# Kernel tuning notes

Measured on AMD Instinct MI355X. Metric: run time of the kernel, lower is better.

## Reference

```python
import math
import jax, jax.numpy as jnp
from jax import lax

D_MODEL = 1024
BATCH = 32
SEQ = 256
DEPTH = 2
DEC_BATCH = 2
DEC_SEQ = 2048
PAST_LEN = 512

GRID_W = 64
N_AH_LAYERS = (DEPTH + 1) // 2
N_ML_LAYERS = DEPTH // 2
A_HEADS = 4
A_KV_HEADS = 2
A_GROUP = A_HEADS // A_KV_HEADS
A_HEAD_DIM = 128
A_Q = A_HEADS * A_HEAD_DIM
A_KV = A_KV_HEADS * A_HEAD_DIM
Q_BLOCK = 128
ROPE_THETA = 10000.0
HY_CH = D_MODEL // 2
HY_BANDS = 8
HY_EMB = 1 + 2 * HY_BANDS
HY_W = 64
HY_TARGET = 1e-2
HY_FAST_PCT = 0.3
HY_SLOW_PCT = 1.5
HY_MAX_DECAY = math.log(HY_TARGET) / HY_FAST_PCT
HY_MIN_DECAY = math.log(HY_TARGET) / HY_SLOW_PCT
AH_IN = A_Q + 2 * A_KV + 3 * HY_CH
AH_OUT = A_Q + HY_CH
ML_HEADS = 8
ML_HEAD_DIM = D_MODEL // ML_HEADS
ML_W = ML_HEADS * ML_HEAD_DIM
ML_IN = 4 * ML_W + 4 * ML_HEADS
ML_CHUNK = 64
D_FF = 2816
NORM_EPS = 1e-6
NEG_BIG = -1e30


def rms_norm(x, g):
    xf = x.astype(jnp.float32)
    y = xf * lax.rsqrt(jnp.mean(xf * xf, axis=-1, keepdims=True) + NORM_EPS)
    return (y * g.astype(jnp.float32)).astype(x.dtype)


def modulate(x, g, shift, scale):
    return rms_norm(x, g) * (1.0 + scale) + shift


def dwconv3(x, w, b):
    L = x.shape[1]
    xp = jnp.pad(x, ((0, 0), (1, 1), (0, 0)))
    return xp[:, :L] * w[0] + xp[:, 1:L + 1] * w[1] + xp[:, 2:] * w[2] + b


def axial_rope(L):
    rows = L // GRID_W
    row = jnp.repeat(jnp.arange(rows, dtype=jnp.float32), GRID_W)
    col = jnp.tile(jnp.arange(GRID_W, dtype=jnp.float32), rows)
    n_freq = A_HEAD_DIM // 4
    inv = ROPE_THETA ** (-jnp.arange(n_freq, dtype=jnp.float32) / n_freq)
    ang = jnp.concatenate([row[:, None] * inv, col[:, None] * inv], axis=-1)
    return jnp.cos(ang), jnp.sin(ang)


def apply_rope(x, cos, sin):
    half = x.shape[-1] // 2
    xf = x.astype(jnp.float32)
    x1, x2 = xf[..., :half], xf[..., half:]
    c, s = cos[None, :, None, :], sin[None, :, None, :]
    return jnp.concatenate([x1 * c - x2 * s, x1 * s + x2 * c], axis=-1).astype(x.dtype)


def block_attention(q, k, v):
    B, Lq = q.shape[0], q.shape[1]
    nb = Lq // Q_BLOCK
    qb = q.astype(jnp.float32).reshape(B, nb, Q_BLOCK, A_KV_HEADS, A_GROUP, A_HEAD_DIM)
    qb = jnp.moveaxis(qb, 1, 0)
    kf, vf = k.astype(jnp.float32), v.astype(jnp.float32)
    scale = A_HEAD_DIM ** -0.5

    def one_block(qi):
        s = jnp.einsum('bqkgd,bskd->bkgqs', qi, kf) * scale
        p = jax.nn.softmax(s, axis=-1)
        return jnp.einsum('bkgqs,bskd->bqkgd', p, vf)

    o = lax.map(one_block, qb)
    return jnp.moveaxis(o, 0, 1).reshape(B, Lq, A_Q).astype(q.dtype)


def hyena_filters(L, w1, b1, w2, b2, w3, b3, sin_freq):
    t = jnp.linspace(0.0, 1.0, L, dtype=jnp.float32)
    bands = jnp.arange(1, HY_BANDS + 1, dtype=jnp.float32)
    ang = 2.0 * jnp.pi * t[:, None] * bands
    z = jnp.concatenate([t[:, None], jnp.cos(ang), jnp.sin(ang)], axis=-1)
    h = jnp.sin(sin_freq[0] * (z @ w1 + b1))
    h = jnp.sin(sin_freq[1] * (h @ w2 + b2))
    filt = (h @ w3 + b3).astype(jnp.float32)
    deltas = jnp.abs(jnp.linspace(HY_MIN_DECAY, HY_MAX_DECAY, HY_CH, dtype=jnp.float32))
    window = jnp.exp(-t[:, None] * deltas)
    filt = filt.reshape(L, 2, HY_CH) * window[:, None, :]
    return filt[:, 0], filt[:, 1]


def long_conv(v, h):
    L = v.shape[1]
    n = 2 * L
    V = jnp.fft.rfft(v, n=n, axis=1)
    Hf = jnp.fft.rfft(h, n=n, axis=0)
    return jnp.fft.irfft(V * Hf[None], n=n, axis=1)[:, :L]


def hyena_mixer(u, conv_w, conv_b, w1, b1, w2, b2, w3, b3, sin_freq, skip):
    L = u.shape[1]
    uc = dwconv3(u, conv_w, conv_b)
    x0, x1, v = uc[..., :HY_CH], uc[..., HY_CH:2 * HY_CH], uc[..., 2 * HY_CH:]
    v = (v * x1).astype(jnp.float32)
    h_f, h_b = hyena_filters(L, w1, b1, w2, b2, w3, b3, sin_freq)
    y = long_conv(v, h_f) + jnp.flip(long_conv(jnp.flip(v, axis=1), h_b), axis=1) + skip * v
    return (y * x0).astype(u.dtype)


def attn_hyena_mixer(x, lat, w_in, w_out, q_norm, k_norm, hy):
    B, L, _ = x.shape
    proj = x @ w_in
    q = rms_norm(proj[..., :A_Q].reshape(B, L, A_HEADS, A_HEAD_DIM), q_norm)
    k = rms_norm(proj[..., A_Q:A_Q + A_KV].reshape(B, L, A_KV_HEADS, A_HEAD_DIM), k_norm)
    v = proj[..., A_Q + A_KV:A_Q + 2 * A_KV].reshape(B, L, A_KV_HEADS, A_HEAD_DIM)
    u = proj[..., A_Q + 2 * A_KV:]
    if lat is None:
        k_all, v_all = k, v
    else:
        (cos, sin), ctx_k, ctx_v = lat
        q = apply_rope(q, cos, sin)
        k_all = jnp.concatenate([apply_rope(k, cos, sin), ctx_k.astype(k.dtype)], axis=1)
        v_all = jnp.concatenate([v, ctx_v.astype(v.dtype)], axis=1)
    attn = block_attention(q, k_all, v_all)
    hyo = hyena_mixer(u, *hy)
    out = jnp.concatenate([attn, hyo], axis=-1) @ w_out
    return out, k, v


def mlstm_chunked(q, k, v, ig, fg, C0, n0, m0):
    B, H, L, dh = q.shape
    nc = L // ML_CHUNK

    def chunks(a):
        return jnp.moveaxis(a.reshape(B, H, nc, ML_CHUNK, *a.shape[3:]), 2, 0)

    lower = jnp.tril(jnp.ones((ML_CHUNK, ML_CHUNK), dtype=bool))

    def step(carry, inp):
        C, n, m = carry
        qc, kc, vc, ic, lfc = inp
        b = jnp.cumsum(lfc, axis=-1)
        dmat = jnp.where(lower, b[..., :, None] - b[..., None, :] + ic[..., None, :], NEG_BIG)
        inter = b + m[..., None]
        mt = jnp.maximum(inter, jnp.max(dmat, axis=-1))
        w_intra = jnp.exp(dmat - mt[..., None])
        w_inter = jnp.exp(inter - mt)
        s = jnp.einsum('bhtd,bhsd->bhts', qc, kc) * w_intra
        num = w_inter[..., None] * jnp.einsum('bhvk,bhtk->bhtv', C, qc) + jnp.einsum('bhts,bhsv->bhtv', s, vc)
        den = w_inter * jnp.einsum('bhk,bhtk->bht', n, qc) + jnp.sum(s, axis=-1)
        h = num / jnp.maximum(jnp.abs(den), jnp.exp(-mt))[..., None]
        m_new = mt[..., -1]
        w_state = jnp.exp(b[..., -1] + m - m_new)
        w_tok = jnp.exp(b[..., -1:] - b + ic - m_new[..., None])
        C_new = w_state[..., None, None] * C + jnp.einsum('bhs,bhsv,bhsk->bhvk', w_tok, vc, kc)
        n_new = w_state[..., None] * n + jnp.einsum('bhs,bhsk->bhk', w_tok, kc)
        return (C_new, n_new, m_new), h

    (C, n, m), h = lax.scan(step, (C0, n0, m0),
                            (chunks(q), chunks(k), chunks(v), chunks(ig), chunks(jax.nn.log_sigmoid(fg))))
    h = jnp.moveaxis(h, 0, 2).reshape(B, H, L, dh)
    return h, (C, n, m)


def mlstm_mixer(x, C0, n0, m0, w_in, b_gates, conv_w, conv_b, head_norm, w_out):
    B, L, _ = x.shape
    proj = x @ w_in
    qk = jax.nn.silu(dwconv3(proj[..., :2 * ML_W], conv_w, conv_b))
    v = proj[..., 2 * ML_W:3 * ML_W]
    o = proj[..., 3 * ML_W:4 * ML_W]
    gates = (proj[..., 4 * ML_W:] + b_gates).astype(jnp.float32)
    gates = gates.reshape(B, L, 4, ML_HEADS).transpose(2, 0, 3, 1)

    def heads(a):
        return a.reshape(B, L, ML_HEADS, ML_HEAD_DIM).transpose(0, 2, 1, 3).astype(jnp.float32)

    q = heads(qk[..., :ML_W])
    k = heads(qk[..., ML_W:]) * (ML_HEAD_DIM ** -0.5)
    vh = heads(v)
    C0, n0, m0 = C0.astype(jnp.float32), n0.astype(jnp.float32), m0.astype(jnp.float32)
    h_f, (Cf, nf, mf) = mlstm_chunked(q, k, vh, gates[0], gates[2], C0[:, 0], n0[:, 0], m0[:, 0])

    def rev(a):
        return jnp.flip(a, axis=2)

    h_b, (Cb, nb, mb) = mlstm_chunked(rev(q), rev(k), rev(vh), rev(gates[1]), rev(gates[3]),
                                      C0[:, 1], n0[:, 1], m0[:, 1])
    h = (h_f + rev(h_b)).transpose(0, 2, 1, 3)
    h = rms_norm(h, head_norm.reshape(ML_HEADS, ML_HEAD_DIM)).reshape(B, L, ML_W).astype(x.dtype)
    out = (h * jax.nn.sigmoid(o)) @ w_out
    state = (jnp.stack([Cf, Cb], axis=1), jnp.stack([nf, nb], axis=1), jnp.stack([mf, mb], axis=1))
    return out, state


def conv_ffn(x, w_up, conv_w, conv_b, w_down):
    h = dwconv3(x @ w_up, conv_w, conv_b)
    return (jax.nn.gelu(h[..., :D_FF], approximate=False) * h[..., D_FF:]) @ w_down


def setup_inputs(seed: int = 0) -> dict:
    key = jax.random.key(seed)
    keys = iter(jax.random.split(key, 64))

    def nrm(shape, scale):
        return scale * jax.random.normal(next(keys), shape, jnp.float32)

    def gain(shape):
        return 1.0 + nrm(shape, 0.05)

    LA, LM = N_AH_LAYERS, N_ML_LAYERS
    inp = {}
    inp['x_prompt'] = nrm((BATCH, SEQ, D_MODEL), 1.0)
    inp['x_sample'] = nrm((DEC_BATCH, DEC_SEQ, D_MODEL), 1.0)
    inp['cache_attn_k'] = nrm((DEC_BATCH, LA, PAST_LEN, A_KV_HEADS, A_HEAD_DIM), 1.0)
    inp['cache_attn_v'] = nrm((DEC_BATCH, LA, PAST_LEN, A_KV_HEADS, A_HEAD_DIM), 1.0)
    inp['state_mlstm_C'] = nrm((DEC_BATCH, LM, 2, ML_HEADS, ML_HEAD_DIM, ML_HEAD_DIM), 0.3)
    inp['state_mlstm_n'] = nrm((DEC_BATCH, LM, 2, ML_HEADS, ML_HEAD_DIM), 0.3)
    inp['state_mlstm_m'] = jax.random.uniform(next(keys), (DEC_BATCH, LM, 2, ML_HEADS), jnp.float32, 0.0, 3.0)
    inp['c'] = nrm((DEC_BATCH, D_MODEL), 1.0)
    inp['c_ctx'] = nrm((D_MODEL,), 1.0)
    inp['w_mod'] = nrm((DEPTH, D_MODEL, 6 * D_MODEL), 0.5 * D_MODEL ** -0.5)
    inp['b_mod'] = nrm((DEPTH, 6 * D_MODEL), 0.1)
    inp['norm_mix_pre'] = gain((DEPTH, D_MODEL))
    inp['norm_mix_post'] = gain((DEPTH, D_MODEL))
    inp['norm_ffn_pre'] = gain((DEPTH, D_MODEL))
    inp['norm_ffn_post'] = gain((DEPTH, D_MODEL))
# ... rest of the reference not shown
```

## Files before the change

kernel.hip:

```cpp
#include <hip/hip_runtime.h>
#include <hip/hip_cooperative_groups.h>
#include <cstdio>
#include <cstdint>
namespace cg = cooperative_groups;

typedef unsigned short bf16_t;
typedef short bf16x8 __attribute__((ext_vector_type(8)));
typedef short s16x4 __attribute__((ext_vector_type(4)));
typedef float f32x4 __attribute__((ext_vector_type(4)));
typedef float f32x8 __attribute__((ext_vector_type(8)));
typedef float f32x16 __attribute__((ext_vector_type(16)));
typedef unsigned u32x4 __attribute__((ext_vector_type(4)));
typedef unsigned u32x2 __attribute__((ext_vector_type(2)));

constexpr int T_TOK = 12288, TPR = 8192;
constexpr int LDS_BYTES = 131072;
constexpr int NPH = 21;

constexpr size_t OFF_WIN0 = 0, OFF_WOUT0 = 5242880, OFF_WUP0 = 7340032, OFF_WUP1 = 18874368, OFF_WDN0 = 30408704,
                 OFF_WDN1 = 36175872, OFF_WIN1 = 41943040, OFF_WOUT1 = 50855936, OFF_MOD = 52953088, OFF_P = 53100544,
                 OFF_G = 191512576, WS_END = 260718592;
constexpr size_t P_QA = 62914560, P_KA = 75497472, P_VA = 82313216, P_X0 = 89128960;
constexpr size_t P_GT = 100663296, P_A2 = 102236160;
constexpr size_t G_VV = 25165824, G_HB = 25165824;
// ... 79 lines not shown
      a0[0] += s0 * w.x; a0[1] += s0 * w.y; a0[2] += s0 * w.z; a0[3] += s0 * w.w;
      a1[0] += s1 * w.x; a1[1] += s1 * w.y; a1[2] += s1 * w.z; a1[3] += s1 * w.w;
      a2[0] += s2 * w.x; a2[1] += s2 * w.y; a2[2] += s2 * w.z; a2[3] += s2 * w.w;
    }
    __syncthreads();
#pragma unroll
    for (int j = 0; j < 4; ++j) {
      red[kg * 192 + 0 * 64 + cl * 4 + j] = a0[j];
      red[kg * 192 + 1 * 64 + cl * 4 + j] = a1[j];
      red[kg * 192 + 2 * 64 + cl * 4 + j] = a2[j];
    }
    __syncthreads();
    if (tid < 192) {
      float s = 0.f;
#pragma unroll 8
      for (int q = 0; q < 32; ++q) s += red[q * 192 + tid];
      int g = tid / 64, col = cb + (tid % 64);
      modv[(l * 3 + g) * 6144 + col] = s + bmod[l * 6144 + col];
    }
  }
  __syncthreads();
}

__device__ __forceinline__ void filt_phase(const int wv, const Params& p, const int zq, float* F256, float* F2048) {
  const int tidx = ltid(wv);
  extern __shared__ __attribute__((aligned(16))) char shm_raw[];
  float* z = (float*)shm_raw;
  float* h1 = z + 256;
  float* h2 = h1 + 512;
  const int tid = tidx;
  const float *w1 = p.in[zq + 25], *b1 = p.in[zq + 26], *w2 = p.in[zq + 27], *b2 = p.in[zq + 28], *w3 = p.in[zq + 29], *b3 = p.in[zq + 30], *sf = p.in[zq + 31], *skip = p.in[zq + 32];
  const float DMAX = -15.350567286626973f, DMIN = -3.0701134573253946f;
  for (int item = blockIdx.x; item < 288; item += gridDim.x) {
    const int L = item < 32 ? 256 : 2048; const int i0 = item < 32 ? item * 8 : (item - 32) * 8;
    float* F = item < 32 ? F256 : F2048;
    __syncthreads();
    if (tid < 136) {
      const int q = tid / 17, f = tid % 17;
      const float t = (float)(i0 + q) / (float)(L - 1);
      float v;
      if (f == 0) v = t;
      else if (f <= 8) v = cosf(6.283185307179586f * t * (float)f);
      else v = sinf(6.283185307179586f * t * (float)(f - 8));
      z[q * 32 + f] = v;
    }
    __syncthreads();
    { const int q = tid >> 6, u = tid & 63; float a = b1[u];
#pragma unroll 1
      for (int jj = 0; jj < 17; ++jj) a += z[q * 32 + jj] * w1[jj * 64 + u];
      h1[q * 64 + u] = sinf(sf[u] * a); }
    __syncthreads();
    { const int q = tid >> 6, u = tid & 63; float a = b2[u];
#pragma unroll 8
      for (int jj = 0; jj < 64; ++jj) a += h1[q * 64 + jj] * w2[jj * 64 + u];
      h2[q * 64 + u] = sinf(sf[64 + u] * a); }
    __syncthreads();
    {
      const int ch = tid;
      float af[8], ab[8];
#pragma unroll
      for (int q = 0; q < 8; ++q) { af[q] = b3[ch]; ab[q] = b3[512 + ch]; }
#pragma unroll 4
      for (int jj = 0; jj < 64; ++jj) {
        const float wa = w3[jj * 1024 + ch], wb = w3[jj * 1024 + 512 + ch];
#pragma unroll
        for (int q = 0; q < 8; ++q) { const float hh = h2[q * 64 + jj]; af[q] += hh * wa; ab[q] += hh * wb; }
      }
      const float delta = fabsf(DMIN + (DMAX - DMIN) * ((float)ch / 511.f));
#pragma unroll
      for (int q = 0; q < 8; ++q) {
        const int i = i0 + q;
        const float t = (float)i / (float)(L - 1);
        const float win = expf(-t * delta);
        const float sfw = af[q] * win, sbw = ab[q] * win;
        if (i == 0) F[(long)(L - 1) * 512 + ch] = sfw + sbw + skip[ch];
        else { F[(long)(L - 1 + i) * 512 + ch] = sfw; F[(long)(L - 1 - i) * 512 + ch] = sbw; }
      }
    }
  }
  __syncthreads();
}

template <bool FROM_IN, bool HAS_R, bool HAS_A>
__device__ __forceinline__ void row_phase(const int wv, const Params& p, const int zq, const float* __restrict__ R, const float* __restrict__ postg,
                                          const float* __restrict__ modg, int gate_m, float* X,
                                          const float* __restrict__ preg, const float* __restrict__ mods, int shift_m, bf16_t* __restrict__ A) {
  const int tidx = ltid(wv);
  const int wid = wv, lane = tidx & 63;
  for (int row = blockIdx.x * 8 + wid; row < T_TOK; row += gridDim.x * 8) {
    const int g = row < TPR ? 0 : 1 + (row - TPR) / 2048;
    const float* mg = modg + g * 6144;
    const float* ms = mods + g * 6144;
    const float* xin = FROM_IN ? (row < TPR ? p.in[zq + 0] + (long)row * 1024 : p.in[zq + 1] + (long)(row - TPR) * 1024) : (const float*)X + (long)row * 1024;
    float4 x[4];
#pragma unroll
    for (int j = 0; j < 4; ++j) x[j] = *(const float4*)(xin + j * 256 + lane * 4);
    if (HAS_R) {
      float4 r[4]; float ss = 0.f;
#pragma unroll
      for (int j = 0; j < 4; ++j) { r[j] = *(const float4*)(R + (long)row * 1024 + j * 256 + lane * 4); ss += r[j].x * r[j].x + r[j].y * r[j].y + r[j].z * r[j].z + r[j].w * r[j].w; }
      ss = wave_sum(ss); const float rs = rsqrtf(ss * (1.f / 1024.f) + 1e-6f);
#pragma unroll
      for (int j = 0; j < 4; ++j) {
        float4 pg = *(const float4*)(postg + j * 256 + lane * 4);
        float4 gt = *(const float4*)(mg + gate_m * 1024 + j * 256 + lane * 4);
        x[j].x += gt.x * (r[j].x * rs * pg.x); x[j].y += gt.y * (r[j].y * rs * pg.y);
        x[j].z += gt.z * (r[j].z * rs * pg.z); x[j].w += gt.w * (r[j].w * rs * pg.w);
        *(float4*)(X + (long)row * 1024 + j * 256 + lane * 4) = x[j];
      }
    }
    if (HAS_A) {
      float ss = 0.f;
#pragma unroll
      for (int j = 0; j < 4; ++j) ss += x[j].x * x[j].x + x[j].y * x[j].y + x[j].z * x[j].z + x[j].w * x[j].w;
      ss = wave_sum(ss); const float rs = rsqrtf(ss * (1.f / 1024.f) + 1e-6f);
#pragma unroll
      for (int j = 0; j < 4; ++j) {
        float4 pg = *(const float4*)(preg + j * 256 + lane * 4);
        float4 sh = *(const float4*)(ms + shift_m * 1024 + j * 256 + lane * 4);
        float4 sc = *(const float4*)(ms + (shift_m + 1) * 1024 + j * 256 + lane * 4);
        float y0 = x[j].x * rs * pg.x * (1.f + sc.x) + sh.x, y1 = x[j].y * rs * pg.y * (1.f + sc.y) + sh.y;
        float y2 = x[j].z * rs * pg.z * (1.f + sc.z) + sh.z, y3 = x[j].w * rs * pg.w * (1.f + sc.w) + sh.w;
        u32x2 w = {cvtpk(y0, y1), cvtpk(y2, y3)};
        *(u32x2*)(A + (long)row * 1024 + j * 256 + lane * 4) = w;
      }
    }
  }
}

constexpr int BM = 256, BK = 64, HALF = 128, WGM = 8, HT = HALF * BK;
__device__ __forceinline__ int lds_byte(int r, int c) {
  int st = (r >> 4) * 2 + (c >> 5), rr = r & 15, cc = c & 31, ob = rr * 64 + cc * 2;
  return st * 1024 + (ob ^ (((ob >> 9) & 1) << 5));
}
__device__ __forceinline__ void stage_rc(int b, int& R, int& C) {
  int st = b / 1024, sb = b % 1024, swz = sb ^ (((sb >> 9) & 1) << 5);
  R = (st >> 1) * 16 + swz / 64; C = (st & 1) * 32 + (swz % 64) / 2;
}

template <int MODE, int LDC>
__device__ __forceinline__ void gemm_phase(const int wv, const bf16_t* __restrict__ A, const bf16_t* __restrict__ Bt, int N, int K,
                                           void* Cout, float* GT) {
  const int tidx = ltid(wv);
  extern __shared__ __attribute__((aligned(16))) char shm_raw[];
  bf16_t* shm = (bf16_t*)shm_raw;
#define SA(b, h) (shm + ((b) * 2 + (h)) * HT)
#define SB(b, h) (shm + (4 + (b) * 2 + (h)) * HT)
#define STAGE(P, BASE, br, kt) do { const bf16_t* _gb = (BASE) + ((long)(br) * K + (long)(kt) * BK); \
    __builtin_amdgcn_global_load_lds((const unsigned*)(_gb + soff0), (unsigned*)((char*)(P) + sl0), 16, 0, 0); \
    __builtin_amdgcn_global_load_lds((const unsigned*)(_gb + soff1), (unsigned*)((char*)(P) + sl0 + 8192), 16, 0, 0); } while (0)
#define LDA(dst, b, h) _Pragma("unroll") for (int m = 0; m < 4; ++m) _Pragma("unroll") for (int k = 0; k < 2; ++k) \
    dst[m][k] = *reinterpret_cast<const bf16x8*>((char*)SA(b, h) + lds_byte(wr * 64 + m * 16 + fr, k * 32 + fq * 8))
#define LDB(dst, b, h) _Pragma("unroll") for (int n = 0; n < 2; ++n) _Pragma("unroll") for (int k = 0; k < 2; ++k) \
    dst[n][k] = *reinterpret_cast<const bf16x8*>((char*)SB(b, h) + lds_byte(wc * 32 + n * 16 + fr, k * 32 + fq * 8))
#define MMA(ai, bj, At, Bt_) do { __builtin_amdgcn_s_setprio(1); \
    _Pragma("unroll") for (int m = 0; m < 4; ++m) _Pragma("unroll") for (int n = 0; n < 2; ++n) _Pragma("unroll") for (int k = 0; k < 2; ++k) \
      acc[ai][bj][m][n] = __builtin_amdgcn_mfma_f32_16x16x32_bf16(At[m][k], Bt_[n][k], acc[ai][bj][m][n], 0, 0, 0); \
    __builtin_amdgcn_s_setprio(0); } while (0)
#define WAIT_V(n) asm volatile("s_waitcnt vmcnt(" #n ")" ::: "memory")
#define WAIT_L(n) asm volatile("s_waitcnt lgkmcnt(" #n ")" ::: "memory")
#define BAR __builtin_amdgcn_s_barrier()
#define SCHED __builtin_amdgcn_sched_barrier(0)
  const int nM = T_TOK / BM, nN = N / BM, nwg = nM * nN;
  const int wid = wv, lane = tidx & 63, wr = wid >> 2, wc = wid & 3, fr = lane & 15, fq = lane >> 4;
  const int nt = K / BK;
  unsigned soff0, soff1; const int sl0 = tidx * 16;
  { int _r, _c; stage_rc(sl0, _r, _c); soff0 = (unsigned)(_r * K + _c); stage_rc(sl0 + 8192, _r, _c); soff1 = (unsigned)(_r * K + _c); }
  for (int tile = blockIdx.x; tile < nwg; tile += gridDim.x) {
    int wgt = tile;
    { const int q = nwg / 8, r = nwg % 8, xcd = wgt % 8, off = wgt / 8;
      wgt = (xcd < r ? xcd * (q + 1) : r * (q + 1) + (xcd - r) * q) + off; }
    const int nig = WGM * nN, gid = wgt / nig, fm = gid * WGM, gsz = min(nM - fm, WGM);
    const int pm = fm + ((wgt % nig) % gsz), pn = (wgt % nig) / gsz, brow = pm * BM, bcol = pn * BM;
    f32x4 acc[2][2][4][2] = {};
    bf16x8 At[4][2], B0[2][2], B1[2][2];
    STAGE(SB(0, 0), Bt, bcol, 0); STAGE(SA(0, 0), A, brow, 0);
    STAGE(SB(0, 1), Bt, bcol + HALF, 0); STAGE(SA(0, 1), A, brow + HALF, 0);
    if (wr == 1) BAR;
    WAIT_V(4); BAR;
    STAGE(SB(1, 0), Bt, bcol, 1); STAGE(SA(1, 0), A, brow, 1); STAGE(SB(1, 1), Bt, bcol + HALF, 1);
    WAIT_V(6); BAR;
    for (int t = 0; t < nt - 2; t += 2) {
      LDB(B0, 0, 0); SCHED; LDA(At, 0, 0); STAGE(SA(1, 1), A, brow + HALF, t + 1);
// ... 204 lines not shown
  s16x4 r; asm volatile("ds_read_b64_tr_b16 %0, %1 offset:%2" : "=&v"(r) : "v"(vb), "i"(OFF) : "memory"); return r;
}
template <int D0> __device__ __forceinline__ void pv_one(f32x16& od, int vb, bf16x8 pa0, bf16x8 pa1, bf16x8 pa2, bf16x8 pa3) {
  const s16x4 l0 = tr_read<v_rd_off(D0, 0, 0)>(vb), h0 = tr_read<v_rd_off(D0, 0, 1)>(vb), l1 = tr_read<v_rd_off(D0, 1, 0)>(vb), h1 = tr_read<v_rd_off(D0, 1, 1)>(vb);
  const s16x4 l2 = tr_read<v_rd_off(D0, 2, 0)>(vb), h2 = tr_read<v_rd_off(D0, 2, 1)>(vb), l3 = tr_read<v_rd_off(D0, 3, 0)>(vb), h3 = tr_read<v_rd_off(D0, 3, 1)>(vb);
  asm volatile("s_waitcnt lgkmcnt(0)" ::: "memory"); SBAR();
#define PK(L, H) (bf16x8){L[0], L[1], L[2], L[3], H[0], H[1], H[2], H[3]}
  od = __builtin_amdgcn_mfma_f32_32x32x16_bf16(pa0, PK(l0, h0), od, 0, 0, 0);
  od = __builtin_amdgcn_mfma_f32_32x32x16_bf16(pa1, PK(l1, h1), od, 0, 0, 0);
  od = __builtin_amdgcn_mfma_f32_32x32x16_bf16(pa2, PK(l2, h2), od, 0, 0, 0);
  od = __builtin_amdgcn_mfma_f32_32x32x16_bf16(pa3, PK(l3, h3), od, 0, 0, 0);
#undef PK
}
__device__ __forceinline__ void pv_d0(f32x16* o, int vb, bf16x8 pa0, bf16x8 pa1, bf16x8 pa2, bf16x8 pa3) {
  pv_one<0>(o[0], vb, pa0, pa1, pa2, pa3); pv_one<1>(o[1], vb, pa0, pa1, pa2, pa3); pv_one<2>(o[2], vb, pa0, pa1, pa2, pa3); pv_one<3>(o[3], vb, pa0, pa1, pa2, pa3);
}

__device__ __forceinline__ void attn_dense_body(const int wv, const bf16_t* __restrict__ Qb, const bf16_t* __restrict__ Kh, const bf16_t* __restrict__ Vh,
                                                bf16_t* __restrict__ Ob, int seq, char* lds) {
  const int tidx = ltid(wv);
  const int tid = tidx, wid = wv, lane = tid & 63, r32 = lane & 31, hi = lane >> 5;
  bf16_t* V_lds = (bf16_t*)lds; bf16_t* K_lds = (bf16_t*)(lds + 2 * SHM_V);
  float* ws = (float*)(lds + 2 * SHM_V + 2 * SHM_K) + wid * 64; float* li_l = ws; float* al_l = ws + 32;
  float m_reg = -1e30f, l_reg = 0; f32x16 o[4] = {}; bf16x8 qr[8];
  const bf16_t* Qw = Qb + (long)(wid * QBLK + r32) * LDQ + hi * 8;
#pragma unroll
  for (int d0 = 0; d0 < 8; ++d0) qr[d0] = *reinterpret_cast<const bf16x8*>(Qw + d0 * 16);
  const int sr = tid >> 4, sc = (tid & 15) * 8, vst0 = v_st(sr, sc), vst1 = v_st(32 + sr, sc);
  const int vb0 = (int)(uintptr_t)V_lds + v_rd_base(lane);
  bf16x8 sA_vs0, sA_vs1, sA_ks0, sA_ks1, sB_vs0, sB_vs1, sB_ks0, sB_ks1;
#define SLOADA(k0) do { sA_vs0 = *(const bf16x8*)(&Vh[(long)((k0) + sr) * LDK + sc]); sA_vs1 = *(const bf16x8*)(&Vh[(long)((k0) + 32 + sr) * LDK + sc]); \
    sA_ks0 = *(const bf16x8*)(&Kh[(long)((k0) + sr) * LDK + sc]); sA_ks1 = *(const bf16x8*)(&Kh[(long)((k0) + 32 + sr) * LDK + sc]); } while (0)
#define SLOADB(k0) do { sB_vs0 = *(const bf16x8*)(&Vh[(long)((k0) + sr) * LDK + sc]); sB_vs1 = *(const bf16x8*)(&Vh[(long)((k0) + 32 + sr) * LDK + sc]); \
    sB_ks0 = *(const bf16x8*)(&Kh[(long)((k0) + sr) * LDK + sc]); sB_ks1 = *(const bf16x8*)(&Kh[(long)((k0) + 32 + sr) * LDK + sc]); } while (0)
#define SWRITEA(b) do { *(bf16x8*)((char*)V_lds + (b) * SHM_V + vst0) = sA_vs0; *(bf16x8*)((char*)V_lds + (b) * SHM_V + vst1) = sA_vs1; int kc = sc * 2; \
    *(bf16x8*)((char*)K_lds + (b) * SHM_K + KSWZ(sr, kc)) = sA_ks0; *(bf16x8*)((char*)K_lds + (b) * SHM_K + KSWZ(32 + sr, kc)) = sA_ks1; } while (0)
#define SWRITEB(b) do { *(bf16x8*)((char*)V_lds + (b) * SHM_V + vst0) = sB_vs0; *(bf16x8*)((char*)V_lds + (b) * SHM_V + vst1) = sB_vs1; int kc = sc * 2; \
    *(bf16x8*)((char*)K_lds + (b) * SHM_K + KSWZ(sr, kc)) = sB_ks0; *(bf16x8*)((char*)K_lds + (b) * SHM_K + KSWZ(32 + sr, kc)) = sB_ks1; } while (0)
#define SWAIT() asm volatile("s_waitcnt vmcnt(4)" ::: "memory")
#define RESC(a) do { if (__any((a) < 1.f)) { if (hi == 0) al_l[r32] = (a); asm volatile("s_waitcnt lgkmcnt(0)" ::: "memory"); \
    _Pragma("unroll") for (int d = 0; d < 4; ++d) _Pragma("unroll") for (int r = 0; r < 16; ++r) o[d][r] *= al_l[crow(r, hi)]; } } while (0)
  f32x16 pA0, pA1, pB0, pB1; float mnA, mnB, alA, alB; bf16x8 pa0, pa1, pa2, pa3; const int NT = seq / KVBLK;
  SLOADA(0); asm volatile("s_waitcnt vmcnt(0)" ::: "memory"); SWRITEA(0); __syncthreads();
  qkt(pA0, pA1, K_lds, qr, r32, hi); partialSM(pA0, pA1, m_reg, mnA, alA);
  SLOADB(KVBLK); if (2 < NT) SLOADA(2 * KVBLK);
  SWAIT(); SWRITEB(1); __syncthreads();
  for (int j = 1; j + 1 < NT; j += 2) {
    SBAR(); qkt(pB0, pB1, (bf16_t*)((char*)K_lds + SHM_K), qr, r32, hi);
    finishSM(pA0, pA1, alA, l_reg, pa0, pa1, pa2, pa3); SBAR();
    SLOADB((j + 2) * KVBLK); SBAR();
    pv_d0(o, vb0, pa0, pa1, pa2, pa3); partialSM(pB0, pB1, m_reg, mnB, alB);
    __syncthreads(); SWAIT(); SWRITEA(0);
    RESC(alB); __syncthreads();
    SBAR(); qkt(pA0, pA1, K_lds, qr, r32, hi);
    finishSM(pB0, pB1, alB, l_reg, pa0, pa1, pa2, pa3); SBAR();
    if (j + 3 < NT) SLOADA((j + 3) * KVBLK); SBAR();
    pv_d0(o, vb0 + (int)SHM_V, pa0, pa1, pa2, pa3); partialSM(pA0, pA1, m_reg, mnA, alA);
    __syncthreads(); SWAIT(); SWRITEB(1);
    RESC(alA); __syncthreads();
  }
  SBAR(); qkt(pB0, pB1, (bf16_t*)((char*)K_lds + SHM_K), qr, r32, hi);
  finishSM(pA0, pA1, alA, l_reg, pa0, pa1, pa2, pa3); SBAR();
  pv_d0(o, vb0, pa0, pa1, pa2, pa3); partialSM(pB0, pB1, m_reg, mnB, alB);
  __syncthreads(); RESC(alB);
  finishSM(pB0, pB1, alB, l_reg, pa0, pa1, pa2, pa3); SBAR();
  pv_d0(o, vb0 + (int)SHM_V, pa0, pa1, pa2, pa3);
  if (hi == 0) li_l[r32] = l_reg; asm volatile("s_waitcnt lgkmcnt(0)" ::: "memory");
  float rli[16];
#pragma unroll
  for (int r = 0; r < 16; ++r) rli[r] = __builtin_amdgcn_rcpf(li_l[crow(r, hi)]);
  bf16_t* Ow = Ob + (long)(wid * QBLK) * LDO;
#pragma unroll
  for (int r = 0; r < 16; ++r) { int orow = crow(r, hi);
#pragma unroll
    for (int d0 = 0; d0 < 4; ++d0) Ow[(long)orow * LDO + d0 * 32 + r32] = f2bf(o[d0][r] * rli[r]); }
#undef SLOADA
#undef SLOADB
#undef SWRITEA
#undef SWRITEB
#undef SWAIT
#undef RESC
}

__device__ __forceinline__ void hyena_item(const float* __restrict__ F, const float* __restrict__ VV, const bf16_t* __restrict__ X0,
                                           bf16_t* __restrict__ AO, long rowbase, int L, int c, int t0) {
  float y[16], ring[16];
#pragma unroll
  for (int i = 0; i < 16; ++i) { y[i] = 0.f; ring[i] = F[(long)(t0 + i + L - 1) * 512 + c]; }
  const float* vp = VV + rowbase * 512 + c;
  const float* fp = F + (long)(t0 + L - 2) * 512 + c;
  for (int s0 = 0; s0 < L; s0 += 16) {
#pragma unroll
    for (int j = 0; j < 16; ++j) {
      const float vs = vp[(long)(s0 + j) * 512];
      const float nf = fp[-(long)(s0 + j) * 512];
#pragma unroll
      for (int i = 0; i < 16; ++i) y[i] += ring[(i - j) & 15] * vs;
      ring[(15 - j) & 15] = nf;
    }
  }
#pragma unroll
  for (int i = 0; i < 16; ++i) {
    long row = rowbase + t0 + i;
    AO[row * 1024 + 512 + c] = f2bf(y[i] * bf2f(X0[row * 512 + c]));
  }
}

__device__ __forceinline__ void mix0_phase(const int wv, const Params& p, const int zq, const bf16_t* QA, const bf16_t* KA, const bf16_t* VA, const float* VV,
                                           const bf16_t* X0, const float* F256, const float* F2048, bf16_t* AO) {
  extern __shared__ __attribute__((aligned(16))) char shm_raw[];
#ifndef NO_ATTN
  for (int it = blockIdx.x; it < 192; it += gridDim.x) {
    long rowb, krow; int h, seqk;
    if (it < 64) { const int qb = it % 8, b = it / 32; h = (it / 8) % 4; rowb = 8192 + (long)b * 2048 + qb * 256; krow = 8192 + (long)b * 2560; seqk = 2560; }
    else { const int j = it - 64; const int b = j / 4; h = j % 4; rowb = (long)b * 256; krow = rowb; seqk = 256; }
    __syncthreads();
    attn_dense_body(wv, QA + rowb * 512 + h * 128, KA + krow * 256 + (h >> 1) * 128, VA + krow * 256 + (h >> 1) * 128, AO + rowb * 1024 + h * 128, seqk, shm_raw);
  }
#endif
#ifndef NO_HYENA
  const int lane = llane(); const int wid = wv;
  {
    const int G = gridDim.x;
    for (int it = (blockIdx.x + G - 64) % G; it < 256; it += G) {
      const int b = it / 128, cgp = (it / 16) % 8, tg = it % 16;
      hyena_item(F2048, VV, X0, AO, 8192 + (long)b * 2048, 2048, cgp * 64 + lane, tg * 128 + wid * 16);
    }
    const int nl = G > 64 ? G - 64 : G, l0 = G > 64 ? (int)blockIdx.x - 64 : (int)blockIdx.x;
    if (l0 >= 0)
      for (int j = l0; j < 512; j += nl) {
        const int b = j / 16, cgp = (j / 2) % 8, tg = j % 2;
        hyena_item(F256, VV, X0, AO, (long)b * 256, 256, cgp * 64 + lane, tg * 128 + wid * 16);
      }
  }
#endif
  __syncthreads();
}

__device__ __forceinline__ float erf_as(float x) {
  const float ax = fabsf(x);
  const float t = __builtin_amdgcn_rcpf(fmaf(0.3275911f, ax, 1.f));
  float p = fmaf(1.061405429f, t, -1.453152027f);
  p = fmaf(p, t, 1.421413741f); p = fmaf(p, t, -0.284496736f); p = fmaf(p, t, 0.254829592f);
  const float r = 1.f - p * t * __expf(-ax * ax);
  return copysignf(r, x);
}
__device__ __forceinline__ float gelu_f(float x) { return 0.5f * x * (1.f + erf_as(x * 0.70710678118654752f)); }
__device__ __forceinline__ void ffn_act_phase(const int wv, const bf16_t* __restrict__ P, const float* __restrict__ cw, const float* __restrict__ cb, bf16_t* __restrict__ G) {
  const int tidx = ltid(wv);
  const int tid = tidx;
  if (tid >= 352) return;
  const int c8 = tid * 8;
  float w1[3][8], w2[3][8], b1[8], b2[8];
#pragma unroll
  for (int e = 0; e < 8; ++e) {
#pragma unroll
    for (int k = 0; k < 3; ++k) { w1[k][e] = cw[k * 5632 + c8 + e]; w2[k][e] = cw[k * 5632 + 2816 + c8 + e]; }
    b1[e] = cb[c8 + e]; b2[e] = cb[2816 + c8 + e];
  }
  for (int item = blockIdx.x; item < T_TOK / 16; item += gridDim.x) {
    const int r0 = item * 16;
    const int L = r0 < TPR ? 256 : 2048;
    const int tl0 = r0 < TPR ? r0 % 256 : (r0 - TPR) % 2048;
    float am[8], a0[8], ap[8], gm[8], g0[8], gp[8];
    const u32x4 z4 = {0u, 0u, 0u, 0u};
    {
      const bf16_t* b = P + (long)r0 * 5632 + c8;
      u32x4 x = (tl0 > 0) ? *(const u32x4*)(b - 5632) : z4; unpack8(x, am);
      x = (tl0 > 0) ? *(const u32x4*)(b - 5632 + 2816) : z4; unpack8(x, gm);
      x = *(const u32x4*)(b); unpack8(x, a0);
      x = *(const u32x4*)(b + 2816); unpack8(x, g0);
    }
    for (int r = 0; r < 16; ++r) {
      const bf16_t* b = P + (long)(r0 + r) * 5632 + c8;
      const bool vn = (tl0 + r) < L - 1;
      u32x4 x = vn ? *(const u32x4*)(b + 5632) : z4; unpack8(x, ap);
      x = vn ? *(const u32x4*)(b + 5632 + 2816) : z4; unpack8(x, gp);
      float o[8];
#pragma unroll
      for (int e = 0; e < 8; ++e) {
        float h1 = w1[0][e] * am[e] + w1[1][e] * a0[e] + w1[2][e] * ap[e] + b1[e];
        float h2 = w2[0][e] * gm[e] + w2[1][e] * g0[e] + w2[2][e] * gp[e] + b2[e];
        o[e] = gelu_f(h1) * h2;
        am[e] = a0[e]; a0[e] = ap[e]; gm[e] = g0[e]; g0[e] = gp[e];
      }
      *(u32x4*)(G + (long)(r0 + r) * 2816 + c8) = pack8(o);
    }
  }
}

template <int K>
__device__ __forceinline__ f32x16 mma_nt(const bf16_t* A, int lda, const bf16_t* B, int ldb, f32x16 acc, int r32, int hi) {
  bf16x8 a[K / 16], b[K / 16];
#pragma unroll
  for (int k0 = 0; k0 < K / 16; ++k0) {
    a[k0] = *reinterpret_cast<const bf16x8*>(A + r32 * lda + k0 * 16 + 8 * hi);
    b[k0] = *reinterpret_cast<const bf16x8*>(B + r32 * ldb + k0 * 16 + 8 * hi);
  }
#pragma unroll
  for (int k0 = 0; k0 < K / 16; ++k0) acc = __builtin_amdgcn_mfma_f32_32x32x16_bf16(a[k0], b[k0], acc, 0, 0, 0);
  return acc;
}

__device__ __forceinline__ void mlstm_phase(const int wv, const Params& p, const int zq, const bf16_t* __restrict__ P1, const float* __restrict__ GT,
                                            bf16_t* __restrict__ HF, bf16_t* __restrict__ HB) {
  const int tidx = ltid(wv);
  extern __shared__ __attribute__((aligned(16))) char shm_raw[];
  bf16_t* Qs = (bf16_t*)shm_raw;
  bf16_t* Ks = Qs + 64 * 136;
  bf16_t* KwT = Ks + 64 * 136;
  bf16_t* VsT = KwT + 128 * 72;
  bf16_t* Wb = VsT + 128 * 72;
  bf16_t* Cb = Wb + 64 * 72;
  float* gbuf = (float*)(Cb + 128 * 136);
  float* sclv = gbuf + 400; float* wintv = sclv + 64; float* nvec = wintv + 64;
  float* cwl = nvec + 128;
// ... 166 lines not shown
          for (int e = 0; e < 8; ++e) s += f[e]; }
        nvec[tid] = w_state * nvec[tid] + s;
      }
      m = m_new;
      __syncthreads();
    }
    if (seq < 32) {
      float* Co = p.out + O_C + (long)((seq * 2 + dir) * 8 + h) * 16384;
#pragma unroll
      for (int i = 0; i < 2; ++i) { const int kb = (wid & 1) * 2 + i;
#pragma unroll
        for (int r = 0; r < 16; ++r) Co[(vb2 * 32 + crow(r, hi)) * 128 + kb * 32 + r32] = cacc[i][r]; }
      if (tid < 128) p.out[O_N + ((seq * 2 + dir) * 8 + h) * 128 + tid] = nvec[tid];
      if (tid == 0) p.out[O_M + (seq * 2 + dir) * 8 + h] = m;
    }
  }
  __syncthreads();
}

#undef ML_LOADRAW
#undef ML_GATES
__device__ __forceinline__ void mlstm_post(const int wv, const Params& p, const int zq, const bf16_t* __restrict__ HF, const bf16_t* __restrict__ HB,
                                           const bf16_t* __restrict__ P1, bf16_t* __restrict__ A) {
  const int tidx = ltid(wv);
  const int wid = wv, lane = tidx & 63;
  const float* hn = p.in[zq + 37];
  for (int row = blockIdx.x * 8 + wid; row < T_TOK; row += gridDim.x * 8) {
    float hv[16], t0[8], t1[8];
    unpack8(*(const u32x4*)(HF + (long)row * 1024 + lane * 16), hv); unpack8(*(const u32x4*)(HF + (long)row * 1024 + lane * 16 + 8), hv + 8);
    unpack8(*(const u32x4*)(HB + (long)row * 1024 + lane * 16), t0); unpack8(*(const u32x4*)(HB + (long)row * 1024 + lane * 16 + 8), t1);
    float ss = 0.f;
#pragma unroll
    for (int e = 0; e < 8; ++e) { hv[e] += t0[e]; hv[8 + e] += t1[e]; }
#pragma unroll
    for (int e = 0; e < 16; ++e) ss += hv[e] * hv[e];
    ss += __shfl_xor(ss, 1); ss += __shfl_xor(ss, 2); ss += __shfl_xor(ss, 4);
    const float rs = rsqrtf(ss * (1.f / 128.f) + 1e-6f);
    float ov[16];
    unpack8(*(const u32x4*)(P1 + (long)row * 4096 + 3072 + lane * 16), ov); unpack8(*(const u32x4*)(P1 + (long)row * 4096 + 3072 + lane * 16 + 8), ov + 8);
    float y[16];
#pragma unroll
    for (int e = 0; e < 16; ++e) y[e] = hv[e] * rs * hn[lane * 16 + e] * (1.f / (1.f + __expf(-ov[e])));
    *(u32x4*)(A + (long)row * 1024 + lane * 16) = pack8(y);
    *(u32x4*)(A + (long)row * 1024 + lane * 16 + 8) = pack8(y + 8);
  }
}

__device__ __forceinline__ void gsync(const int wv, unsigned* bar, const unsigned k) {
  const int tidx = ltid(wv);
  asm volatile("s_waitcnt vmcnt(0)" ::: "memory");
  __syncthreads();
  if (tidx == 0) {
    __builtin_amdgcn_fence(__ATOMIC_RELEASE, "agent");
    asm volatile("s_waitcnt vmcnt(0)" ::: "memory");
    const unsigned g = blockIdx.x & 7u;
    const unsigned ng = (gridDim.x + 7u - g) >> 3;
    const unsigned ngroups = gridDim.x < 8u ? gridDim.x : 8u;
    const unsigned old = __hip_atomic_fetch_add(bar + g * 32, 1u, __ATOMIC_RELAXED, __HIP_MEMORY_SCOPE_AGENT);
    if (old + 1u == k * ng) {
      const unsigned o2 = __hip_atomic_fetch_add(bar + 256, 1u, __ATOMIC_RELAXED, __HIP_MEMORY_SCOPE_AGENT);
      if (o2 + 1u == k * ngroups) {
#pragma unroll
        for (int q = 0; q < 8; ++q) __hip_atomic_store(bar + 512 + q * 32, k, __ATOMIC_RELAXED, __HIP_MEMORY_SCOPE_AGENT);
      }
    }
    while (__hip_atomic_load(bar + 512 + g * 32, __ATOMIC_RELAXED, __HIP_MEMORY_SCOPE_AGENT) < k) __builtin_amdgcn_s_sleep(4);
    __builtin_amdgcn_fence(__ATOMIC_ACQUIRE, "agent");
    asm volatile("s_waitcnt vmcnt(0)" ::: "memory");
  }
  __syncthreads();
}

__global__ void __launch_bounds__(512) mega(Params p, int ph_lo, int ph_hi) {
  const int wv = __builtin_amdgcn_readfirstlane(threadIdx.x >> 6);
  if (ph_hi < 0) { cg::this_grid().sync(); }
  unsigned* bar = (unsigned*)(p.ws + WS_END);
  char* ws = p.ws;
  bf16_t* Wt_in0 = (bf16_t*)(ws + OFF_WIN0); bf16_t* Wt_out0 = (bf16_t*)(ws + OFF_WOUT0);
  bf16_t* Wt_up0 = (bf16_t*)(ws + OFF_WUP0); bf16_t* Wt_up1 = (bf16_t*)(ws + OFF_WUP1);
  bf16_t* Wt_dn0 = (bf16_t*)(ws + OFF_WDN0); bf16_t* Wt_dn1 = (bf16_t*)(ws + OFF_WDN1);
  bf16_t* Wt_in1 = (bf16_t*)(ws + OFF_WIN1); bf16_t* Wt_out1 = (bf16_t*)(ws + OFF_WOUT1);
  float* modv = (float*)(ws + OFF_MOD);
  char* Pr = ws + OFF_P; char* Gr = ws + OFF_G;
  bf16_t* Pb = (bf16_t*)Pr; float* R = (float*)Pr;
  bf16_t* QA = (bf16_t*)(Pr + P_QA); bf16_t* KA = (bf16_t*)(Pr + P_KA); bf16_t* VA = (bf16_t*)(Pr + P_VA); bf16_t* X0 = (bf16_t*)(Pr + P_X0);
  float* GT = (float*)(Pr + P_GT); bf16_t* A2 = (bf16_t*)(Pr + P_A2);
  bf16_t* A = (bf16_t*)Gr; bf16_t* Gb = (bf16_t*)Gr; float* VV = (float*)(Gr + G_VV);
  bf16_t* HF = (bf16_t*)Gr; bf16_t* HB = (bf16_t*)(Gr + G_HB);
  float* X = p.out;
  float* F256 = p.out + O_C + 512; float* F2048 = p.out + O_C + 512 * 512 + 512;
  const float* mod0 = modv; const float* mod1 = modv + 3 * 6144;
  unsigned bk = 0;
#define PH(i, ...) if (ph_lo <= (i) && (i) < ph_hi) { const int zq = opq(); __VA_ARGS__; if ((i) + 1 < ph_hi) gsync(wv, bar, ++bk); }
  PH(0, {
    conv_w(wv, p.in[zq + 19], Wt_in0, 1024, 2560, 2560);
    conv_w(wv, p.in[zq + 20], Wt_out0, 1024, 1024, 1024);
    conv_w(wv, p.in[zq + 15], Wt_up0, 1024, 5632, 5632);
    conv_w(wv, p.in[zq + 15] + (long)1024 * 5632, Wt_up1, 1024, 5632, 5632);
    conv_w(wv, p.in[zq + 18], Wt_dn0, 2816, 1024, 1024);
    conv_w(wv, p.in[zq + 18] + (long)2816 * 1024, Wt_dn1, 2816, 1024, 1024);
    conv_w(wv, p.in[zq + 33], Wt_in1, 1024, 4128, 4352);
    conv_w(wv, p.in[zq + 38], Wt_out1, 1024, 1024, 1024);
    mod_phase(wv, p, zq, modv);
    filt_phase(wv, p, zq, F256, F2048);
  })
  PH(1, (row_phase<true, false, true>(wv, p, zq, nullptr, nullptr, mod0, 0, nullptr, p.in[zq + 11], mod0, 0, A)))
  PH(2, (gemm_phase<0, 2560>(wv, A, Wt_in0, 2560, 1024, Pb, nullptr)))
  PH(3, post_inproj0(wv, p, zq, Pb, QA, KA, VA, VV, X0))
  PH(4, mix0_phase(wv, p, zq, QA, KA, VA, VV, X0, F256, F2048, A))
  PH(5, (gemm_phase<1, 1024>(wv, A, Wt_out0, 1024, 1024, R, nullptr)))
  PH(6, (row_phase<true, true, true>(wv, p, zq, R, p.in[zq + 12], mod0, 2, X, p.in[zq + 13], mod0, 3, A)))
  PH(7, (gemm_phase<0, 5632>(wv, A, Wt_up0, 5632, 1024, Pb, nullptr)))
  PH(8, ffn_act_phase(wv, Pb, p.in[zq + 16], p.in[zq + 17], Gb))
  PH(9, (gemm_phase<1, 1024>(wv, Gb, Wt_dn0, 1024, 2816, R, nullptr)))
  PH(10, (row_phase<false, true, true>(wv, p, zq, R, p.in[zq + 14], mod0, 5, X, p.in[zq + 11] + 1024, mod1, 0, A)))
  PH(11, (gemm_phase<2, 4096>(wv, A, Wt_in1, 4352, 1024, Pb, GT)))
  PH(13, mlstm_phase(wv, p, zq, Pb, GT, HF, HB))
  PH(14, mlstm_post(wv, p, zq, HF, HB, Pb, A2))
  PH(15, (gemm_phase<1, 1024>(wv, A2, Wt_out1, 1024, 1024, R, nullptr)))
  PH(16, (row_phase<false, true, true>(wv, p, zq, R, p.in[zq + 12] + 1024, mod1, 2, X, p.in[zq + 13] + 1024, mod1, 3, A)))
  PH(17, (gemm_phase<0, 5632>(wv, A, Wt_up1, 5632, 1024, Pb, nullptr)))
  PH(18, ffn_act_phase(wv, Pb, p.in[zq + 16] + 3 * 5632, p.in[zq + 17] + 5632, Gb))
  PH(19, (gemm_phase<1, 1024>(wv, Gb, Wt_dn1, 1024, 2816, R, nullptr)))
  PH(20, (row_phase<false, true, false>(wv, p, zq, R, p.in[zq + 14] + 1024, mod1, 5, X, nullptr, mod1, 0, nullptr)))
#undef PH
}

extern "C" void kernel_launch(void* const* d_in, const int* in_sizes, int n_in, void* d_out, int out_size, void* d_ws, size_t ws_size,
                              hipStream_t stream) {
  static int grid_blocks = 0;
  if (!grid_blocks) {
    if (ws_size < WS_END + 4096) fprintf(stderr, "kernel_launch: workspace too small: %zu < %zu\n", ws_size, (size_t)WS_END);
    hipFuncSetAttribute((const void*)mega, hipFuncAttributeMaxDynamicSharedMemorySize, LDS_BYTES);
    int dev = 0, cus = 0, per = 0;
    hipGetDevice(&dev);
    hipDeviceGetAttribute(&cus, hipDeviceAttributeMultiprocessorCount, dev);
    hipOccupancyMaxActiveBlocksPerMultiprocessor(&per, mega, 512, LDS_BYTES);
    if (per < 1) { fprintf(stderr, "kernel_launch: occupancy query returned %d\n", per); per = 1; }
    grid_blocks = cus;
  }
  Params p{};
  for (int i = 0; i < 39; ++i) p.in[i] = (const float*)d_in[i];
  p.out = (float*)d_out; p.ws = (char*)d_ws;
  int lo = 0, hi = NPH;
  (void)hipMemsetAsync((char*)d_ws + WS_END, 0, 4096, stream);
  void* args[] = {&p, &lo, &hi};
  hipError_t e = hipLaunchCooperativeKernel((void*)mega, dim3(grid_blocks), dim3(512), args, LDS_BYTES, stream);
  if (e != hipSuccess) fprintf(stderr, "cooperative launch failed: %s (grid %d)\n", hipGetErrorString(e), grid_blocks);
}
```

Measured before the change: 1.847 ms.

## Store residual GEMM outputs in bf16, prefetch Hyena loads, dynamic hyena scheduling

The output and down-projection GEMMs now write bf16 instead of fp32, and row_phase reads them back as bf16. This halves the bytes written and re-read for the residual branch but adds rounding before the RMSNorm. Separately, the Hyena convolution loop is double-buffered so the next chunk's V and filter loads overlap the current FMAs. Hyena work items are now handed out through an atomic work queue in workspace instead of a static block assignment. The queue counter must be reset between launches, which is not visible here.

```diff
diff --git a/kernel.hip b/kernel.hip
--- a/kernel.hip
+++ b/kernel.hip
@@ -185,7 +185,7 @@
 }
 
 template <bool FROM_IN, bool HAS_R, bool HAS_A>
-__device__ __forceinline__ void row_phase(const int wv, const Params& p, const int zq, const float* __restrict__ R, const float* __restrict__ postg,
+__device__ __forceinline__ void row_phase(const int wv, const Params& p, const int zq, const bf16_t* __restrict__ R, const float* __restrict__ postg,
                                           const float* __restrict__ modg, int gate_m, float* X,
                                           const float* __restrict__ preg, const float* __restrict__ mods, int shift_m, bf16_t* __restrict__ A) {
   const int tidx = ltid(wv);
@@ -201,7 +201,7 @@
     if (HAS_R) {
       float4 r[4]; float ss = 0.f;
 #pragma unroll
-      for (int j = 0; j < 4; ++j) { r[j] = *(const float4*)(R + (long)row * 1024 + j * 256 + lane * 4); ss += r[j].x * r[j].x + r[j].y * r[j].y + r[j].z * r[j].z + r[j].w * r[j].w; }
+      for (int j = 0; j < 4; ++j) { const u32x2 rw = *(const u32x2*)(R + (long)row * 1024 + j * 256 + lane * 4); r[j] = make_float4(bflo(rw[0]), bfhi(rw[0]), bflo(rw[1]), bfhi(rw[1])); ss += r[j].x * r[j].x + r[j].y * r[j].y + r[j].z * r[j].z + r[j].w * r[j].w; }
       ss = wave_sum(ss); const float rs = rsqrtf(ss * (1.f / 1024.f) + 1e-6f);
 #pragma unroll
       for (int j = 0; j < 4; ++j) {
@@ -572,27 +572,29 @@
 #undef RESC
 }
 
-__device__ __forceinline__ void hyena_item(const float* __restrict__ F, const float* __restrict__ VV, const bf16_t* __restrict__ X0,
-                                           bf16_t* __restrict__ AO, long rowbase, int L, int c, int t0) {
+__device__ __forceinline__ void hyena_item(const float* __restrict__ Fu, const float* __restrict__ Vu, const bf16_t* __restrict__ Xu,
+                                           bf16_t* __restrict__ Au, int L, int t0, unsigned ln) {
   float y[16], ring[16];
 #pragma unroll
-  for (int i = 0; i < 16; ++i) { y[i] = 0.f; ring[i] = F[(long)(t0 + i + L - 1) * 512 + c]; }
-  const float* vp = VV + rowbase * 512 + c;
-  const float* fp = F + (long)(t0 + L - 2) * 512 + c;
-  for (int s0 = 0; s0 < L; s0 += 16) {
-#pragma unroll
-    for (int j = 0; j < 16; ++j) {
-      const float vs = vp[(long)(s0 + j) * 512];
-      const float nf = fp[-(long)(s0 + j) * 512];
-#pragma unroll
-      for (int i = 0; i < 16; ++i) y[i] += ring[(i - j) & 15] * vs;
-      ring[(15 - j) & 15] = nf;
-    }
-  }
+  for (int i = 0; i < 16; ++i) { y[i] = 0.f; const float* fr = Fu + (long)(t0 + i + L - 1) * 512; ring[i] = fr[ln]; }
+  const float* fp = Fu + (long)(t0 + L - 2) * 512;
+  float va[16], fa[16], vb[16], fb[16];
+#define HY_LOAD(V, Fq, S) _Pragma("unroll") for (int j = 0; j < 16; ++j) { const float* vr_ = Vu + (long)((S) + j) * 512; const float* fr_ = fp - (long)((S) + j) * 512; V[j] = vr_[ln]; Fq[j] = fr_[ln]; }
+#define HY_STEP(V, Fq) _Pragma("unroll") for (int j = 0; j < 16; ++j) { const float vs = V[j]; \
+    _Pragma("unroll") for (int i = 0; i < 16; ++i) y[i] += ring[(i - j) & 15] * vs; ring[(15 - j) & 15] = Fq[j]; }
+  HY_LOAD(va, fa, 0)
+  for (int s0 = 0; s0 < L; s0 += 32) {
+    HY_LOAD(vb, fb, s0 + 16)
+    HY_STEP(va, fa)
+    if (s0 + 32 < L) { HY_LOAD(va, fa, s0 + 32) }
+    HY_STEP(vb, fb)
+  }
+#undef HY_LOAD
+#undef HY_STEP
 #pragma unroll
   for (int i = 0; i < 16; ++i) {
-    long row = rowbase + t0 + i;
-    AO[row * 1024 + 512 + c] = f2bf(y[i] * bf2f(X0[row * 512 + c]));
+    const bf16_t* xr = Xu + (long)(t0 + i) * 512; bf16_t* ar = Au + (long)(t0 + i) * 1024;
+    ar[ln] = f2bf(y[i] * bf2f(xr[ln]));
   }
 }
 
@@ -611,17 +613,22 @@
 #ifndef NO_HYENA
   const int lane = llane(); const int wid = wv;
   {
-    const int G = gridDim.x;
-    for (int it = (blockIdx.x + G - 64) % G; it < 256; it += G) {
-      const int b = it / 128, cgp = (it / 16) % 8, tg = it % 16;
-      hyena_item(F2048, VV, X0, AO, 8192 + (long)b * 2048, 2048, cgp * 64 + lane, tg * 128 + wid * 16);
-    }
-    const int nl = G > 64 ? G - 64 : G, l0 = G > 64 ? (int)blockIdx.x - 64 : (int)blockIdx.x;
-    if (l0 >= 0)
-      for (int j = l0; j < 512; j += nl) {
-        const int b = j / 16, cgp = (j / 2) % 8, tg = j % 2;
-        hyena_item(F256, VV, X0, AO, (long)b * 256, 256, cgp * 64 + lane, tg * 128 + wid * 16);
-      }
+    unsigned* qctr = (unsigned*)(p.ws + WS_END) + 768;
+    volatile int* sidx = (volatile int*)(shm_raw + 120000);
+    for (;;) {
+      __syncthreads();
+      if (ltid(wv) == 0) *sidx = (int)__hip_atomic_fetch_add(qctr, 1u, __ATOMIC_RELAXED, __HIP_MEMORY_SCOPE_AGENT);
+      __syncthreads();
+      const int it = __builtin_amdgcn_readfirstlane(*sidx);
+      if (it >= 768) break;
+      if (it < 256) {
+        const int b = it / 128, cgp = (it / 16) % 8, tg = it % 16;
+        { const long rb = 8192 + (long)b * 2048; hyena_item(F2048 + cgp * 64, VV + rb * 512 + cgp * 64, X0 + rb * 512 + cgp * 64, AO + rb * 1024 + 512 + cgp * 64, 2048, tg * 128 + wid * 16, (unsigned)lane); }
+      } else {
+        const int jj = it - 256; const int b = jj / 16, cgp = (jj / 2) % 8, tg = jj % 2;
+        { const long rb = (long)b * 256; hyena_item(F256 + cgp * 64, VV + rb * 512 + cgp * 64, X0 + rb * 512 + cgp * 64, AO + rb * 1024 + 512 + cgp * 64, 256, tg * 128 + wid * 16, (unsigned)lane); }
+      }
+    }
   }
 #endif
   __syncthreads();
@@ -954,7 +961,7 @@
   bf16_t* Wt_in1 = (bf16_t*)(ws + OFF_WIN1); bf16_t* Wt_out1 = (bf16_t*)(ws + OFF_WOUT1);
   float* modv = (float*)(ws + OFF_MOD);
   char* Pr = ws + OFF_P; char* Gr = ws + OFF_G;
-  bf16_t* Pb = (bf16_t*)Pr; float* R = (float*)Pr;
+  bf16_t* Pb = (bf16_t*)Pr; bf16_t* R = (bf16_t*)Pr;
   bf16_t* QA = (bf16_t*)(Pr + P_QA); bf16_t* KA = (bf16_t*)(Pr + P_KA); bf16_t* VA = (bf16_t*)(Pr + P_VA); bf16_t* X0 = (bf16_t*)(Pr + P_X0);
   float* GT = (float*)(Pr + P_GT); bf16_t* A2 = (bf16_t*)(Pr + P_A2);
   bf16_t* A = (bf16_t*)Gr; bf16_t* Gb = (bf16_t*)Gr; float* VV = (float*)(Gr + G_VV);
@@ -980,20 +987,20 @@
   PH(2, (gemm_phase<0, 2560>(wv, A, Wt_in0, 2560, 1024, Pb, nullptr)))
   PH(3, post_inproj0(wv, p, zq, Pb, QA, KA, VA, VV, X0))
   PH(4, mix0_phase(wv, p, zq, QA, KA, VA, VV, X0, F256, F2048, A))
-  PH(5, (gemm_phase<1, 1024>(wv, A, Wt_out0, 1024, 1024, R, nullptr)))
+  PH(5, (gemm_phase<0, 1024>(wv, A, Wt_out0, 1024, 1024, R, nullptr)))
   PH(6, (row_phase<true, true, true>(wv, p, zq, R, p.in[zq + 12], mod0, 2, X, p.in[zq + 13], mod0, 3, A)))
   PH(7, (gemm_phase<0, 5632>(wv, A, Wt_up0, 5632, 1024, Pb, nullptr)))
   PH(8, ffn_act_phase(wv, Pb, p.in[zq + 16], p.in[zq + 17], Gb))
-  PH(9, (gemm_phase<1, 1024>(wv, Gb, Wt_dn0, 1024, 2816, R, nullptr)))
+  PH(9, (gemm_phase<0, 1024>(wv, Gb, Wt_dn0, 1024, 2816, R, nullptr)))
   PH(10, (row_phase<false, true, true>(wv, p, zq, R, p.in[zq + 14], mod0, 5, X, p.in[zq + 11] + 1024, mod1, 0, A)))
   PH(11, (gemm_phase<2, 4096>(wv, A, Wt_in1, 4352, 1024, Pb, GT)))
   PH(13, mlstm_phase(wv, p, zq, Pb, GT, HF, HB))
   PH(14, mlstm_post(wv, p, zq, HF, HB, Pb, A2))
-  PH(15, (gemm_phase<1, 1024>(wv, A2, Wt_out1, 1024, 1024, R, nullptr)))
+  PH(15, (gemm_phase<0, 1024>(wv, A2, Wt_out1, 1024, 1024, R, nullptr)))
   PH(16, (row_phase<false, true, true>(wv, p, zq, R, p.in[zq + 12] + 1024, mod1, 2, X, p.in[zq + 13] + 1024, mod1, 3, A)))
   PH(17, (gemm_phase<0, 5632>(wv, A, Wt_up1, 5632, 1024, Pb, nullptr)))
   PH(18, ffn_act_phase(wv, Pb, p.in[zq + 16] + 3 * 5632, p.in[zq + 17] + 5632, Gb))
-  PH(19, (gemm_phase<1, 1024>(wv, Gb, Wt_dn1, 1024, 2816, R, nullptr)))
+  PH(19, (gemm_phase<0, 1024>(wv, Gb, Wt_dn1, 1024, 2816, R, nullptr)))
   PH(20, (row_phase<false, true, false>(wv, p, zq, R, p.in[zq + 14] + 1024, mod1, 5, X, nullptr, mod1, 0, nullptr)))
 #undef PH
 }
```

After: 1.831 ms. No clear change (-0.9%).
